# Kernel optimization log

Measured on AMD Instinct MI355X. Metric: run time of the kernel, lower is better.

Reference implementation:

```python
import math
import jax, jax.numpy as jnp
from jax import lax
import numpy as np

D_MODEL = 2048
BATCH = 4
SEQ = 2048
DEPTH = 2

N_EVEN = (DEPTH + 1) // 2
N_ODD = DEPTH // 2

NSA_HEADS = 8
NSA_GROUPS = 2
NSA_HPG = NSA_HEADS // NSA_GROUPS
NSA_DIM = 128
CMP_LEN = 32
CMP_STRIDE = 16
SEL_LEN = 64
N_SELECT = 8
WINDOW = 512

DIFF_HEADS = 8
DIFF_QK = 64
DIFF_V = 2 * DIFF_QK

RET_HEADS = 8
RET_QK = 256
RET_V = 512
RET_CHUNK = 128
ROPE_BASE = 10000.0

D_FF = 5632

NUM_BUCKETS = 32
MAX_DISTANCE = 128
ATT_HEADS = NSA_HEADS + DIFF_HEADS

Q_BLOCK = 128
ALPHA = (2 * DEPTH) ** 0.25
BETA = (8 * DEPTH) ** -0.25
LN_EPS = 1e-5
NEG = -1e30

A_SPLITS = [NSA_HEADS * NSA_DIM] + [NSA_GROUPS * NSA_DIM] * 6 + [NSA_HEADS * 3, DIFF_HEADS * 2 * DIFF_QK, DIFF_HEADS * 2 * DIFF_QK, DIFF_HEADS * DIFF_V]
A_WIDTH = sum(A_SPLITS)
MIX_A_OUT = NSA_HEADS * NSA_DIM + DIFF_HEADS * DIFF_V
RET_SPLITS = [RET_HEADS * RET_QK, RET_HEADS * RET_QK, RET_HEADS * RET_V, RET_HEADS * RET_V]
RET_WIDTH = sum(RET_SPLITS)


def _split(y, sizes):
    idx = np.cumsum(sizes)[:-1].tolist()
    return jnp.split(y, idx, axis=-1)


def layer_norm(x, g, b):
    xf = x.astype(jnp.float32)
    mu = jnp.mean(xf, -1, keepdims=True)
    var = jnp.mean(jnp.square(xf - mu), -1, keepdims=True)
    return ((xf - mu) * lax.rsqrt(var + LN_EPS) * g + b).astype(x.dtype)


def swiglu(x, w_in, w_out):
    gate, up = jnp.split(x @ w_in, 2, axis=-1)
    return (jax.nn.silu(gate) * up) @ w_out


def t5_bucket(dist):
    n = jnp.maximum(dist, 0)
    max_exact = NUM_BUCKETS // 2
    nf = jnp.maximum(n, 1).astype(jnp.float32)
    large = max_exact + (jnp.log(nf / max_exact) / math.log(MAX_DISTANCE / max_exact) * (NUM_BUCKETS - max_exact)).astype(jnp.int32)
    large = jnp.minimum(large, NUM_BUCKETS - 1)
    return jnp.where(n < max_exact, n, large)


def masked_softmax(s, mask):
    return jax.nn.softmax(jnp.where(mask, s.astype(jnp.float32), NEG), axis=-1)


def compress(kv, pos, w1, w2):
    B, T, G, dh = kv.shape
    nc = (T - CMP_LEN) // CMP_STRIDE + 1
    idx = np.arange(nc)[:, None] * CMP_STRIDE + np.arange(CMP_LEN)[None, :]
    blk = kv[:, idx] + pos[:, None, :]
    blk = blk.transpose(0, 1, 3, 2, 4).reshape(B, nc, G, CMP_LEN * dh)
    return jax.nn.gelu(blk @ w1) @ w2


def cmp_to_sel_matrix(nc, ns):
    start = np.arange(nc) * CMP_STRIDE
    end = start + CMP_LEN
    s0 = np.arange(ns) * SEL_LEN
    s1 = s0 + SEL_LEN
    ov = np.clip(np.minimum(end[:, None], s1[None, :]) - np.maximum(start[:, None], s0[None, :]), 0, None)
    return (ov / CMP_LEN).astype(np.float32)


def nsa_attention(q, kc, vc, ks, vs, kw, vw, gates, bias_tab, pos_k, w1_k, w2_k, pos_v, w1_v, w2_v):
    B, T, H, dh = q.shape
    G, HPG = NSA_GROUPS, NSA_HPG
    scale = dh ** -0.5
    qg = q.reshape(B, T, G, HPG, dh)
    tpos = jnp.arange(T)
    nq = T // Q_BLOCK

    kcmp = compress(kc, pos_k, w1_k, w2_k)
    vcmp = compress(vc, pos_v, w1_v, w2_v)
    nc = kcmp.shape[1]
    blk_end = jnp.arange(nc) * CMP_STRIDE + CMP_LEN - 1
    dist = tpos[:, None] - blk_end[None, :]
    bias = bias_tab[t5_bucket(dist)].reshape(T, nc, G, HPG).transpose(2, 3, 0, 1)
    s = jnp.einsum('btghd,bcgd->bghtc', qg, kcmp) * scale + bias
    p = masked_softmax(s, dist >= 0) * (tpos >= CMP_LEN - 1).astype(jnp.float32)[:, None]
    o_cmp = jnp.einsum('bghtc,bcgd->btghd', p.astype(vcmp.dtype), vcmp).reshape(B, T, H, dh)

    ns = T // SEL_LEN
    m = jnp.asarray(cmp_to_sel_matrix(nc, ns))
    imp = jnp.einsum('bghtc,cj->bgtj', p, m)
    jblk = jnp.arange(ns)[None, :]
    tblk = (tpos // SEL_LEN)[:, None]
    forced = (jblk == 0) | (jblk == tblk) | (jblk == tblk - 1)
    score = jnp.where(jblk > tblk, -jnp.inf, jnp.where(forced, jnp.inf, imp))
    n_sel = min(N_SELECT, ns)
    _, sel = lax.top_k(score, n_sel)

    kb = ks.reshape(B, ns, SEL_LEN, G, dh).transpose(0, 3, 1, 2, 4)
    vb = vs.reshape(B, ns, SEL_LEN, G, dh).transpose(0, 3, 1, 2, 4)
    gather = jax.vmap(jax.vmap(lambda blocks, ix: blocks[ix]))
    tab_g = bias_tab.reshape(NUM_BUCKETS, G, HPG).transpose(1, 0, 2)
    gidx = jnp.arange(G)[None, :, None, None]

    def sel_block(c):
        t0 = c * Q_BLOCK
        qc = lax.dynamic_slice_in_dim(qg, t0, Q_BLOCK, axis=1)
        ic = lax.dynamic_slice_in_dim(sel, t0, Q_BLOCK, axis=2)
        kg = gather(kb, ic).reshape(B, G, Q_BLOCK, n_sel * SEL_LEN, dh)
        vg = gather(vb, ic).reshape(B, G, Q_BLOCK, n_sel * SEL_LEN, dh)
        kpos = (ic[..., None] * SEL_LEN + jnp.arange(SEL_LEN)).reshape(B, G, Q_BLOCK, n_sel * SEL_LEN)
        d = (t0 + jnp.arange(Q_BLOCK))[None, None, :, None] - kpos
        bb = tab_g[gidx, t5_bucket(d)].transpose(0, 1, 4, 2, 3)
        sc = jnp.einsum('bqghd,bgqkd->bghqk', qc, kg) * scale + bb
        pp = masked_softmax(sc, (d >= 0)[:, :, None])
        return jnp.einsum('bghqk,bgqkd->bqghd', pp.astype(vg.dtype), vg)

    o_slc = lax.map(sel_block, jnp.arange(nq)).transpose(1, 0, 2, 3, 4, 5).reshape(B, T, H, dh)

    kwp = jnp.pad(kw, ((0, 0), (WINDOW, 0), (0, 0), (0, 0)))
    vwp = jnp.pad(vw, ((0, 0), (WINDOW, 0), (0, 0), (0, 0)))
    kw_len = WINDOW + Q_BLOCK

    def win_block(c):
        t0 = c * Q_BLOCK
        qc = lax.dynamic_slice_in_dim(qg, t0, Q_BLOCK, axis=1)
        kc_ = lax.dynamic_slice_in_dim(kwp, t0, kw_len, axis=1)
        vc_ = lax.dynamic_slice_in_dim(vwp, t0, kw_len, axis=1)
        tq = t0 + jnp.arange(Q_BLOCK)
        kp = t0 - WINDOW + jnp.arange(kw_len)
        d = tq[:, None] - kp[None, :]
        mask = (d >= 0) & (d < WINDOW) & (kp >= 0)[None, :]
        bb = bias_tab[t5_bucket(d)].reshape(Q_BLOCK, kw_len, G, HPG).transpose(2, 3, 0, 1)
        sc = jnp.einsum('bqghd,bkgd->bghqk', qc, kc_) * scale + bb
        pp = masked_softmax(sc, mask)
        return jnp.einsum('bghqk,bkgd->bqghd', pp.astype(vc_.dtype), vc_)

    o_win = lax.map(win_block, jnp.arange(nq)).transpose(1, 0, 2, 3, 4, 5).reshape(B, T, H, dh)

    o = gates[..., 0:1] * o_cmp + gates[..., 1:2] * o_slc + gates[..., 2:3] * o_win
    return o.reshape(B, T, H * dh)


def diff_attention(q, k, v, bias_tab, lam, lam_init, subln_g):
    B, T, H, _, dq = q.shape
    scale = dq ** -0.5
    nq = T // Q_BLOCK
    kpos = jnp.arange(T)

    def blk(c):
        t0 = c * Q_BLOCK
        qc = lax.dynamic_slice_in_dim(q, t0, Q_BLOCK, axis=1)
        tq = t0 + jnp.arange(Q_BLOCK)
        d = tq[:, None] - kpos[None, :]
        bb = bias_tab[t5_bucket(d)].transpose(2, 0, 1)[:, None]
        s = jnp.einsum('bqhcd,bkhcd->bhcqk', qc, k) * scale + bb
        p = masked_softmax(s, d >= 0)
        a = p[:, :, 0] - lam * p[:, :, 1]
        return jnp.einsum('bhqk,bkhd->bqhd', a.astype(v.dtype), v)

    o = lax.map(blk, jnp.arange(nq)).transpose(1, 0, 2, 3, 4).reshape(B, T, H, -1)
    of = o.astype(jnp.float32)
    of = of * lax.rsqrt(jnp.mean(jnp.square(of), -1, keepdims=True) + LN_EPS) * subln_g * (1.0 - lam_init)
    return of.astype(q.dtype).reshape(B, T, H * of.shape[-1])


def hybrid_attention(x, w_in, w_out, rel_bias, cmp_pos, cmp_w1, cmp_w2, lam_q1, lam_k1, lam_q2, lam_k2, subln_g, layer_idx):
    B, T, _ = x.shape
    G = NSA_GROUPS
    (nq_, kc, vc, ks, vs, kw, vw, gt, dq_, dk_, dv_) = _split(x @ w_in, A_SPLITS)
    rg = lambda a: a.reshape(B, T, G, NSA_DIM)
    o_nsa = nsa_attention(nq_.reshape(B, T, NSA_HEADS, NSA_DIM), rg(kc), rg(vc), rg(ks), rg(vs), rg(kw), rg(vw),
                          jax.nn.sigmoid(gt.reshape(B, T, NSA_HEADS, 3)), rel_bias[:, :NSA_HEADS],
                          cmp_pos[0], cmp_w1[0], cmp_w2[0], cmp_pos[1], cmp_w1[1], cmp_w2[1])
    lam_init = 0.8 - 0.6 * math.exp(-0.3 * layer_idx)
    f32 = jnp.float32
    lam = (jnp.exp(jnp.sum(lam_q1.astype(f32) * lam_k1.astype(f32)))
           - jnp.exp(jnp.sum(lam_q2.astype(f32) * lam_k2.astype(f32))) + lam_init)
    o_diff = diff_attention(dq_.reshape(B, T, DIFF_HEADS, 2, DIFF_QK), dk_.reshape(B, T, DIFF_HEADS, 2, DIFF_QK),
                            dv_.reshape(B, T, DIFF_HEADS, DIFF_V), rel_bias[:, NSA_HEADS:], lam, lam_init, subln_g)
    return jnp.concatenate([o_nsa, o_diff], axis=-1) @ w_out


def rotary(x):
    T, d = x.shape[1], x.shape[-1]
    inv = ROPE_BASE ** (-jnp.arange(0, d, 2, dtype=jnp.float32) / d)
    ang = jnp.arange(T, dtype=jnp.float32)[:, None] * inv[None, :]
    cos = jnp.cos(ang)[None, :, None, :]
    sin = jnp.sin(ang)[None, :, None, :]
    x1, x2 = jnp.split(x.astype(jnp.float32), 2, axis=-1)
    return jnp.concatenate([x1 * cos - x2 * sin, x1 * sin + x2 * cos], axis=-1)


def retention_block(x, w_in, w_out):
    B, T, _ = x.shape
    H, dk, dv, C = RET_HEADS, RET_QK, RET_V, RET_CHUNK
    f32 = jnp.float32
    q, k, v, g = _split(x @ w_in, RET_SPLITS)
    q = rotary(q.reshape(B, T, H, dk))
    k = rotary(k.reshape(B, T, H, dk)) * dk ** -0.5
    v = v.reshape(B, T, H, dv).astype(f32)
    log_gamma = jnp.log(1.0 - 2.0 ** (-5.0 - jnp.arange(H, dtype=f32)))
    i = jnp.arange(C, dtype=f32)
    rel = i[:, None] - i[None, :]
    decay = jnp.where(rel >= 0, jnp.exp(jnp.maximum(rel, 0.0)[None] * log_gamma[:, None, None]), 0.0)
    q_decay = jnp.exp((i + 1.0)[None, :] * log_gamma[:, None])
    k_decay = jnp.exp((C - 1.0 - i)[None, :] * log_gamma[:, None])
    chunk_decay = jnp.exp(C * log_gamma)
    n = T // C

    def to_chunks(a):
        return a.reshape(B, n, C, H, a.shape[-1]).transpose(1, 0, 3, 2, 4)

    def step(state, inp):
        qc, kc, vc = inp
        inner = jnp.einsum('bhij,bhje->bhie', jnp.einsum('bhid,bhjd->bhij', qc, kc) * decay, vc)
        cross = jnp.einsum('bhid,bhde->bhie', qc, state) * q_decay[..., None]
        state = state * chunk_decay[:, None, None] + jnp.einsum('bhjd,bhje->bhde', kc * k_decay[..., None], vc)
# ... rest of the reference not shown
```

## Files before the change

kernel.hip:

```cpp
#include <hip/hip_runtime.h>
#include <hip/hip_cooperative_groups.h>
#include <cstdio>
#include <cstdint>
namespace cg = cooperative_groups;
namespace pg8 {
#define PG8_LAS __attribute__((address_space(3)))
typedef unsigned short bf16_t;
typedef short bf16x8 __attribute__((ext_vector_type(8)));
typedef float f32x4 __attribute__((ext_vector_type(4)));
typedef unsigned u32x4 __attribute__((ext_vector_type(4)));
constexpr int BM = 256, BK = 64, HALF = 128, HTB = HALF * BK * 2  , STAGE_BYTES = 8 * HTB, NXCD = 8, WGM = 8;

__host__ __device__ __forceinline__ int lds_byte(int r, int c) { const int st = (r >> 4) * 2 + (c >> 5), rr = r & 15, cc = c & 31, ob = rr * 64 + cc * 2; return st * 1024 + (ob ^ (((ob >> 9) & 1) << 5)); }
__host__ __device__ __forceinline__ void stage_rc(int b, int& R, int& C) { const int st = b / 1024, sb = b % 1024, swz = sb ^ (((sb >> 9) & 1) << 5); R = (st >> 1) * 16 + swz / 64; C = (st & 1) * 32 + (swz % 64) / 2; }
__host__ __device__ __forceinline__ int perm32(int rho) { const int n = rho >> 4, i = rho & 15; return 8 * (i >> 2) + 4 * n + (i & 3); }

struct Unit { int pm, pn; };
struct Gemm { const bf16_t* A; const bf16_t* Bt; int M, N, K; };

struct StaticOrder {
    int nM, nN, nwg, G, c;
    __host__ __device__ void init(int M, int N, int G_, int c_) { nM = M / BM; nN = N / BM; nwg = nM * nN; G = G_; c = c_; }
    __host__ __device__ bool next(int i, Unit& u) const {
        const long L = (long)i * G + c; if (L >= nwg) return false;
// ... 124 lines not shown
    S.a_ready(cur);
    if constexpr (SP2) {
        PG8_STAGE(PG8_SB(0, 0), cB, voffB); PG8_STAGE(PG8_SB(0, 1), cB + hstep, voffB); PG8_STAGE(PG8_SA(0, 0), cA, voffA); PG8_STAGE(PG8_SA(0, 1), cA + hstep, voffA);
        if (wr == 1) PG8_BAR;
        PG8_WAIT_V(2); PG8_BAR;
        PG8_STAGE(PG8_SB(1, 0), cB + kstep, voffB); PG8_STAGE(PG8_SA(1, 0), cA + kstep, voffA); PG8_STAGE(PG8_SB(1, 1), cB + hstep + kstep, voffB);
        PG8_WAIT_V(6); PG8_BAR;
    } else {
        PG8_STAGE(PG8_SB(0, 0), cB, voffB); PG8_STAGE(PG8_SA(0, 0), cA, voffA); PG8_STAGE(PG8_SB(0, 1), cB + hstep, voffB); PG8_STAGE(PG8_SA(0, 1), cA + hstep, voffA);
        if (wr == 1) PG8_BAR;
        PG8_WAIT_V(4); PG8_BAR;
        PG8_STAGE(PG8_SB(1, 0), cB + kstep, voffB); PG8_STAGE(PG8_SA(1, 0), cA + kstep, voffA); PG8_STAGE(PG8_SB(1, 1), cB + hstep + kstep, voffB);
        PG8_WAIT_V(6); PG8_BAR;
    }
    for (;;) {
        const bool has_next = S.next(ui + 1, nxt);
        const char* nA = has_next ? (const char*)g.A + (size_t)nxt.pm * tstep : cA; const char* nB = has_next ? (const char*)g.Bt + (size_t)nxt.pn * tstep : cB;
        for (int t = 0; t < nt; t += 2) {
            const bool last = (t == nt - 2);
            const char* a1 = cA + (size_t)(t + 1) * kstep;
            const char* a2 = last ? nA : cA + (size_t)(t + 2) * kstep; const char* b2 = last ? nB : cB + (size_t)(t + 2) * kstep;
            const char* a3 = a2 + kstep; const char* b3 = b2 + kstep;
            if (last && has_next) S.a_ready(nxt);
            if constexpr (SP2) {
            PG8_LDB(B0, 0, 0); PG8_LDB(B1, 0, 1); PG8_SCHED; PG8_LDA(At, 0, 0); PG8_STAGE(PG8_SA(1, 1), a1 + hstep, voffA);
            PG8_WAIT_V(8); PG8_WAIT_L(0); PG8_BAR; PG8_MMA(0, 0, At, B0); PG8_MMA(0, 1, At, B1); PG8_BAR; PG8_SCHED;
            PG8_LDA(At, 0, 1); PG8_STAGE(PG8_SB(0, 0), b2, voffB); PG8_STAGE(PG8_SB(0, 1), b2 + hstep, voffB); PG8_STAGE(PG8_SA(0, 0), a2, voffA);
            PG8_WAIT_V(8); PG8_WAIT_L(0); PG8_BAR; PG8_MMA(1, 0, At, B0); PG8_MMA(1, 1, At, B1); PG8_BAR; PG8_SCHED;
            PG8_LDB(B0, 1, 0); PG8_LDB(B1, 1, 1); PG8_SCHED; PG8_LDA(At, 1, 0); PG8_STAGE(PG8_SA(0, 1), a2 + hstep, voffA);
            PG8_WAIT_V(8); PG8_WAIT_L(0); PG8_BAR; PG8_MMA(0, 0, At, B0); PG8_MMA(0, 1, At, B1); PG8_BAR; PG8_SCHED;
            PG8_LDA(At, 1, 1); PG8_STAGE(PG8_SB(1, 0), b3, voffB); PG8_STAGE(PG8_SB(1, 1), b3 + hstep, voffB); PG8_STAGE(PG8_SA(1, 0), a3, voffA);
            PG8_WAIT_V(8); PG8_WAIT_L(0); PG8_BAR; PG8_MMA(1, 0, At, B0); PG8_MMA(1, 1, At, B1); PG8_BAR; PG8_SCHED;
            } else {
            PG8_LDB(B0, 0, 0); PG8_SCHED; PG8_LDA(At, 0, 0); PG8_STAGE(PG8_SA(1, 1), a1 + hstep, voffA);
            PG8_WAIT_L(8); PG8_BAR; PG8_WAIT_L(0); PG8_MMA(0, 0, At, B0); PG8_BAR; PG8_SCHED;
            PG8_LDB(B1, 0, 1); PG8_STAGE(PG8_SB(0, 0), b2, voffB);
            PG8_BAR; PG8_WAIT_L(0); PG8_MMA(0, 1, At, B1); PG8_BAR;
            PG8_LDA(At, 0, 1); PG8_STAGE(PG8_SA(0, 0), a2, voffA);
            PG8_BAR; PG8_WAIT_L(0); PG8_MMA(1, 0, At, B0); PG8_BAR; PG8_SCHED;
            PG8_STAGE(PG8_SB(0, 1), b2 + hstep, voffB);
            PG8_WAIT_V(6); PG8_BAR; PG8_MMA(1, 1, At, B1); PG8_BAR;
            PG8_LDB(B0, 1, 0); PG8_SCHED; PG8_LDA(At, 1, 0); PG8_STAGE(PG8_SA(0, 1), a2 + hstep, voffA);
            PG8_WAIT_L(8); PG8_BAR; PG8_WAIT_L(0); PG8_MMA(0, 0, At, B0); PG8_BAR; PG8_SCHED;
            PG8_LDB(B1, 1, 1); PG8_STAGE(PG8_SB(1, 0), b3, voffB);
            PG8_BAR; PG8_WAIT_L(0); PG8_MMA(0, 1, At, B1); PG8_BAR;
            PG8_LDA(At, 1, 1); PG8_STAGE(PG8_SA(1, 0), a3, voffA);
            PG8_BAR; PG8_WAIT_L(0); PG8_MMA(1, 0, At, B0); PG8_BAR; PG8_SCHED;
            PG8_STAGE(PG8_SB(1, 1), b3 + hstep, voffB);
            PG8_WAIT_V(6); PG8_BAR; PG8_MMA(1, 1, At, B1); PG8_BAR;
            }
        }
        if constexpr (ALIGN_EPI) { if (wr == 0) PG8_BAR; }
        if constexpr (!Epi::AFTER_DRAIN) { E(acc, cur, wr, wc, fr, fq); S.done(cur); }
        if (!has_next) break;
#pragma unroll
        for (int a = 0; a < 2; ++a)
#pragma unroll
            for (int b = 0; b < 2; ++b)
#pragma unroll
                for (int m = 0; m < 4; ++m)
#pragma unroll
                    for (int n = 0; n < 2; ++n) acc[a][b][m][n] = (f32x4){0.f, 0.f, 0.f, 0.f};
        cur = nxt; cA = nA; cB = nB; ++ui;
        if constexpr (ALIGN_EPI) { if (wr == 1) PG8_BAR; }
    }
    PG8_WAIT_V(0);
    if constexpr (!ALIGN_EPI) { if (wr == 0) PG8_BAR; }
    PG8_BAR;
    if constexpr (Epi::AFTER_DRAIN) { E.fused(acc, cur, wr, wc, fr, fq, lds, wid, lane); S.done(cur); }
#undef PG8_SA
#undef PG8_SB
#undef PG8_STAGE
#undef PG8_LDA
#undef PG8_LDB
#undef PG8_MMA
#undef PG8_WAIT_V
#undef PG8_WAIT_L
#undef PG8_BAR
#undef PG8_SCHED
}
}

constexpr int NWAVES = 8, NTHR = 512;
constexpr int BATCH = 4, T = 2048, M = BATCH * T, D = 2048, FF = 5632;
constexpr int APW = 5888;
constexpr int RPW = 12288;
constexpr int AC_Q = 0, AC_KC = 1024, AC_VC = 1280, AC_KS = 1536, AC_VS = 1792, AC_KW = 2048, AC_VW = 2304, AC_DQ = 2560, AC_DK = 3584, AC_DV = 4608, AC_GT = 5632;
constexpr float LN_EPS = 1e-5f, NEGF = -1e30f;
constexpr float ALPHA = 1.41421356237309515f;
constexpr size_t MiB = 1u << 20;
constexpr size_t WS_WFI = 0;
constexpr size_t WS_WFO = WS_WFI + 176 * MiB;
constexpr size_t WS_WAI = WS_WFO + 88 * MiB;
constexpr size_t WS_WAO = WS_WAI + 23 * MiB;
constexpr size_t WS_WRI = WS_WAO + 8 * MiB;
constexpr size_t WS_WRO = WS_WRI + 48 * MiB;
constexpr size_t WS_W1T = WS_WRO + 16 * MiB;
constexpr size_t WS_W2T = WS_W1T + 2 * MiB;
constexpr size_t WS_ROPE = WS_W2T + 1 * MiB;
constexpr size_t WS_XB = WS_ROPE + 2 * MiB;
constexpr size_t WS_XF = WS_XB + 32 * MiB;
constexpr size_t WS_Y = WS_XF + 64 * MiB;
constexpr size_t WS_H = WS_Y + 64 * MiB;
constexpr size_t WS_AP = WS_H + 88 * MiB;
constexpr size_t WS_RP = WS_AP + 92 * MiB;
constexpr size_t WS_OB = WS_RP + 192 * MiB;
constexpr size_t WS_CMP = WS_OB + 64 * MiB;
constexpr size_t WS_END = WS_CMP + 1 * MiB;
constexpr int LDS_BYTES = 147456;

#define LAS __attribute__((address_space(3)))
typedef unsigned short bf16_t;
typedef short bf16x8 __attribute__((ext_vector_type(8)));
typedef short s16x4 __attribute__((ext_vector_type(4)));
typedef float f32x4 __attribute__((ext_vector_type(4)));
typedef unsigned u32x4 __attribute__((ext_vector_type(4)));
typedef unsigned u32x2 __attribute__((ext_vector_type(2)));
typedef LAS unsigned char* ldsp;
#define LDS_WAIT() asm volatile("s_waitcnt lgkmcnt(0)" ::: "memory")
using pg8::cvt_pk_bf16;

__device__ __forceinline__ float wave_sum(float v) {
#pragma unroll
    for (int o = 1; o < 64; o <<= 1) v += __shfl_xor(v, o);
    return v;
}
__device__ __forceinline__ float bf2f(bf16_t b) { return __uint_as_float(((unsigned)b) << 16); }
__device__ __forceinline__ bf16x8 pack_bf8(const f32x4 a, const f32x4 b) { return __builtin_bit_cast(bf16x8, pg8::pack8(a, b)); }

__device__ const unsigned char T5B[116] = {0, 1, 2, 3, 4, 5, 6, 7, 8, 9, 10, 11, 12, 13, 14, 15, 16, 16, 16, 17, 17, 18, 18, 18, 19, 19, 19, 20, 20, 20, 20, 21, 21, 21, 21, 22, 22, 22, 22, 22, 23, 23, 23, 23, 23, 23,
    24, 24, 24, 24, 24, 24, 25, 25, 25, 25, 25, 25, 25, 26, 26, 26, 26, 26, 26, 26, 26, 27, 27, 27, 27, 27, 27, 27, 27, 27, 27, 28, 28, 28, 28, 28, 28, 28, 28, 28, 28, 29, 29, 29, 29, 29, 29, 29, 29, 29, 29, 29, 29,
    30, 30, 30, 30, 30, 30, 30, 30, 30, 30, 30, 30, 30, 30, 31, 31, 31};
constexpr int BT_N = 132;
__device__ __forceinline__ void fill_btab(LAS float* btab, const float* rel_bias, int head0, int nh, int tid) {
    for (int e = tid; e < nh * 129; e += NTHR) { const int h = e / 129, i = e % 129; const int bk = i < 113 ? (int)T5B[i] : 31; btab[h * BT_N + i] = rel_bias[bk * 16 + head0 + h]; }
}

__device__ __forceinline__ int map_row(int mode, int n) {
    if (mode == 1) { const int up = n >= FF, j = up ? n - FF : n; return 256 * (j >> 7) + (up ? 128 : 0) + (j & 127); }
    if (mode == 2) { return n < 2560 ? n : (n < 2584 ? AC_GT + (n - 2560) : n - 24); }
    return n;
}
__device__ __forceinline__ void transpose_item(const float* W, int K, int N, bf16_t* WT, int mode, LAS float* scr, int item, int lane) {
    const int nblk = (N + 63) >> 6, kb = item / nblk, nb = item - kb * nblk, k0 = 64 * kb, n0 = 64 * nb;
    const int c4 = 4 * (lane & 15);
#pragma unroll 4
    for (int i = 0; i < 16; ++i) { const int r = 4 * i + (lane >> 4);
        f32x4 v = {0.f, 0.f, 0.f, 0.f};
        if (n0 + c4 + 3 < N) v = *(const f32x4*)(W + (size_t)(k0 + r) * N + n0 + c4);
        LAS float* s = scr + r * 65 + c4; s[0] = v.x; s[1] = v.y; s[2] = v.z; s[3] = v.w; }
    LDS_WAIT();
    const int c = lane & 7;
#pragma unroll
    for (int j = 0; j < 8; ++j) { const int n = (lane >> 3) + 8 * j; const LAS float* s = scr + (8 * c) * 65 + n;
        u32x4 o; o.x = cvt_pk_bf16(s[0], s[65]); o.y = cvt_pk_bf16(s[130], s[195]); o.z = cvt_pk_bf16(s[260], s[325]); o.w = cvt_pk_bf16(s[390], s[455]);
        if (n0 + n < N) *(u32x4*)(WT + (size_t)map_row(mode, n0 + n) * K + k0 + 8 * c) = o; }
    LDS_WAIT();
}
__device__ __forceinline__ void transpose_mat(const float* W, int K, int N, bf16_t* WT, int mode, LAS float* scr, int gw, int ngw, int lane) {
    const int nitems = (K >> 6) * ((N + 63) >> 6);
    for (int it = gw; it < nitems; it += ngw) transpose_item(W, K, N, WT, mode, scr, it, lane);
}

__device__ __forceinline__ void ln_phase(const float* Y, const float* gain, const float* bias, float* xf, bf16_t* xb, int gw, int ngw, int lane) {
    f32x4 g[8], bb[8];
#pragma unroll
    for (int j = 0; j < 8; ++j) { g[j] = *(const f32x4*)(gain + 4 * lane + 256 * j); bb[j] = *(const f32x4*)(bias + 4 * lane + 256 * j); }
    for (int row = gw; row < M; row += ngw) {
        const float* yr = Y + (size_t)row * D + 4 * lane;
        f32x4 v[8]; float s = 0.f;
#pragma unroll
        for (int j = 0; j < 8; ++j) { v[j] = *(const f32x4*)(yr + 256 * j); s += (v[j].x + v[j].y) + (v[j].z + v[j].w); }
        const float mean = wave_sum(s) * (1.f / D); float s2 = 0.f;
#pragma unroll
        for (int j = 0; j < 8; ++j) { v[j] = v[j] - mean; s2 += (v[j].x * v[j].x + v[j].y * v[j].y) + (v[j].z * v[j].z + v[j].w * v[j].w); }
        const float rstd = __builtin_amdgcn_rsqf(wave_sum(s2) * (1.f / D) + LN_EPS);
#pragma unroll
        for (int j = 0; j < 8; ++j) { const f32x4 o = v[j] * rstd * g[j] + bb[j];
            *(f32x4*)(xf + (size_t)row * D + 4 * lane + 256 * j) = o;
            if (xb) { u32x2 w; w.x = cvt_pk_bf16(o.x, o.y); w.y = cvt_pk_bf16(o.z, o.w); *(u32x2*)(xb + (size_t)row * D + 4 * lane + 256 * j) = w; } }
    }
}

template <int ROWS, int ROWBYTES>
__device__ __forceinline__ void stage_rows(ldsp dst, int dstride, const bf16_t* src, size_t pitch, int tid) {
    constexpr int CPR = ROWBYTES / 16, TOT = ROWS * CPR, IT = TOT / NTHR, U = IT < 4 ? IT : 4;
    static_assert(TOT % NTHR == 0 && IT % U == 0, "stage_rows geometry");
#pragma unroll 1
    for (int i0 = 0; i0 < IT; i0 += U) {
        u32x4 v[U];
#pragma unroll
        for (int u = 0; u < U; ++u) { const int idx = tid + (i0 + u) * NTHR, r = idx / CPR, c = idx - r * CPR; v[u] = *(const u32x4*)(src + (size_t)r * pitch + c * 8); }
// ... 238 lines not shown
            if (!((uni >> j) & 1u)) continue;
            __syncthreads();
            stage_rows<64, 256>(Ksh, DKS, AP + (size_t)(b * T + 64 * j) * APW + AC_KS + grp * 128, APW, tid);
            stage_rows<64, 256>(Vsh, DVS, AP + (size_t)(b * T + 64 * j) * APW + AC_VS + grp * 128, APW, tid);
            __syncthreads();
            const unsigned mine = (mysel >> j) & 1u;
            if (__ballot(mine) == 0ull) continue;
            nsa_stream_tile<1>(64 * j, tq, mine, Ksh, Vsh, bt, qf, m, l, ot, fr, g, lane);
        }
        l += __shfl_xor(l, 16); l += __shfl_xor(l, 32);
        const float sc = gate[1] / l;
#pragma unroll
        for (int nb = 0; nb < 8; ++nb) res[nb] = res[nb] + ot[nb] * sc;
    }
    {
        float m = NEGF, l = 0.f;
#pragma unroll
        for (int nb = 0; nb < 8; ++nb) ot[nb] = (f32x4){0.f, 0.f, 0.f, 0.f};
        const int kt_lo = max(0, (t0 - 511) >> 6);
        for (int kt = kt_lo; kt <= tblk; ++kt) {
            __syncthreads();
            stage_rows<64, 256>(Ksh, DKS, AP + (size_t)(b * T + 64 * kt) * APW + AC_KW + grp * 128, APW, tid);
            stage_rows<64, 256>(Vsh, DVS, AP + (size_t)(b * T + 64 * kt) * APW + AC_VW + grp * 128, APW, tid);
            __syncthreads();
            nsa_stream_tile<2>(64 * kt, tq, 1u, Ksh, Vsh, bt, qf, m, l, ot, fr, g, lane);
        }
        l += __shfl_xor(l, 16); l += __shfl_xor(l, 32);
        const float sc = gate[2] / l;
#pragma unroll
        for (int nb = 0; nb < 8; ++nb) res[nb] = res[nb] + ot[nb] * sc;
    }
    bf16_t* orow = OB + (size_t)(b * T + tq) * D + head * 128;
#pragma unroll
    for (int nb = 0; nb < 8; ++nb) { u32x2 w; w.x = cvt_pk_bf16(res[nb][0], res[nb][1]); w.y = cvt_pk_bf16(res[nb][2], res[nb][3]); *(u32x2*)(orow + 16 * nb + 4 * g) = w; }
}

constexpr int RKS = 528, RVS = 1056;
static_assert(64 * RKS + 64 * RVS <= 131072, "ret lds");
__device__ __forceinline__ void ret_item(int b, int h, int qb, const bf16_t* RP, bf16_t* OB, ldsp lds, int tid, int wave, int lane) {
    const int fr = lane & 15, g = lane >> 4;
    ldsp Ksh = lds, Vsh = lds + 64 * RKS;
    const int t0 = 128 * qb, tq = t0 + 16 * wave + fr, tqmax = t0 + 16 * wave + 15;
    const size_t rowq = (size_t)(b * T + tq) * RPW;
    bf16x8 qf[8];
#pragma unroll
    for (int ks = 0; ks < 8; ++ks) qf[ks] = *(const bf16x8*)(RP + rowq + h * 256 + 32 * ks + 8 * g);
    f32x4 ot[32];
#pragma unroll
    for (int nb = 0; nb < 32; ++nb) ot[nb] = (f32x4){0.f, 0.f, 0.f, 0.f};
    const float lg2 = log2f(1.0f - exp2f(-5.0f - (float)h));
    const int ntile = 2 * qb + 2;
    for (int kt = 0; kt < ntile; ++kt) {
        __syncthreads();
        stage_rows<64, 512>(Ksh, RKS, RP + (size_t)(b * T + 64 * kt) * RPW + 2048 + h * 256, RPW, tid);
        stage_rows<64, 1024>(Vsh, RVS, RP + (size_t)(b * T + 64 * kt) * RPW + 4096 + h * 512, RPW, tid);
        __syncthreads();
        if (64 * kt > tqmax) continue;
        f32x4 st[4];
        qk_tile<8>(st, Ksh, RKS, qf, fr, g);
#pragma unroll
        for (int a = 0; a < 4; ++a)
#pragma unroll
            for (int j = 0; j < 4; ++j) { const int kpos = 64 * kt + 32 * (a >> 1) + 8 * g + 4 * (a & 1) + j, d = tq - kpos;
                st[a][j] = d >= 0 ? st[a][j] * exp2f((float)d * lg2) : 0.f; }
        pv_tile<32>(ot, Vsh, RVS, pack_bf8(st[0], st[1]), pack_bf8(st[2], st[3]), lane);
    }
    float s = 0.f;
#pragma unroll
    for (int nb = 0; nb < 32; ++nb) s += (ot[nb][0] + ot[nb][1]) + (ot[nb][2] + ot[nb][3]);
    s += __shfl_xor(s, 16); s += __shfl_xor(s, 32);
    const float mu = s * (1.f / 512.f); float s2 = 0.f;
#pragma unroll
    for (int nb = 0; nb < 32; ++nb) { ot[nb] = ot[nb] - mu; s2 += (ot[nb][0] * ot[nb][0] + ot[nb][1] * ot[nb][1]) + (ot[nb][2] * ot[nb][2] + ot[nb][3] * ot[nb][3]); }
    s2 += __shfl_xor(s2, 16); s2 += __shfl_xor(s2, 32);
    const float rstd = __builtin_amdgcn_rsqf(s2 * (1.f / 512.f) + LN_EPS);
    const bf16_t* grow = RP + rowq + 8192 + h * 512;
    bf16_t* orow = OB + (size_t)(b * T + tq) * 4096 + h * 512;
#pragma unroll
    for (int nb = 0; nb < 32; ++nb) { const u32x2 gr = *(const u32x2*)(grow + 16 * nb + 4 * g);
        const float g0 = __uint_as_float(gr.x << 16), g1 = __uint_as_float(gr.x & 0xffff0000u), g2 = __uint_as_float(gr.y << 16), g3 = __uint_as_float(gr.y & 0xffff0000u);
        u32x2 w; w.x = cvt_pk_bf16(ot[nb][0] * rstd * g0, ot[nb][1] * rstd * g1); w.y = cvt_pk_bf16(ot[nb][2] * rstd * g2, ot[nb][3] * rstd * g3); *(u32x2*)(orow + 16 * nb + 4 * g) = w; }
}

struct Args { const float* in[18]; float* out; unsigned char* ws; };
__global__ void __launch_bounds__(NTHR, 2) fwd_megakernel(Args args) {
    extern __shared__ __attribute__((aligned(16))) unsigned char lds_raw[];
    cg::grid_group grid = cg::this_grid();
    ldsp lds = (ldsp)lds_raw;
    const int G = gridDim.x, bx = blockIdx.x, ngw = G * NWAVES;
#define PHASE_IDS() int tid = threadIdx.x; asm volatile("" : "+v"(tid)); const int lane = tid & 63, wave = __builtin_amdgcn_readfirstlane(tid >> 6), gw = bx * NWAVES + wave; (void)lane; (void)gw;
#define OPQ(p) ({ auto _p = (p); asm volatile("" : "+s"(_p)); _p; })
#define WSP(TY, off) ((TY*)(OPQ(args.ws) + (off)))
#define INP(i) ((const float*)OPQ(args.in[i]))
#define x_in INP(0)
#define ffn_w_in INP(1)
#define ffn_w_out INP(2)
#define ln_gain INP(3)
#define ln_bias INP(4)
#define rel_bias INP(5)
#define a_w_in INP(6)
#define a_w_out INP(7)
#define cmp_pos INP(8)
#define cmp_w1 INP(9)
#define cmp_w2 INP(10)
#define ret_w_in INP(16)
#define ret_w_out INP(17)
#define WFI WSP(bf16_t, WS_WFI)
#define WFO WSP(bf16_t, WS_WFO)
#define WAI WSP(bf16_t, WS_WAI)
#define WAO WSP(bf16_t, WS_WAO)
#define WRI WSP(bf16_t, WS_WRI)
#define WRO WSP(bf16_t, WS_WRO)
#define W1T WSP(bf16_t, WS_W1T)
#define W2T WSP(bf16_t, WS_W2T)
#define ROPE_C WSP(float, WS_ROPE)
#define ROPE_S WSP(float, WS_ROPE + (size_t)T * 128 * 4)
#define XB WSP(bf16_t, WS_XB)
#define XF WSP(float, WS_XF)
#define Y WSP(float, WS_Y)
#define HB WSP(bf16_t, WS_H)
#define AP WSP(bf16_t, WS_AP)
#define RP WSP(bf16_t, WS_RP)
#define OB WSP(bf16_t, WS_OB)
#define CMP WSP(bf16_t, WS_CMP)

    {
        PHASE_IDS();
        LAS float* scr = (LAS float*)(lds + wave * 16640);
        for (int f = 0; f < 4; ++f) {
            transpose_mat(ffn_w_in + (size_t)f * D * 2 * FF, D, 2 * FF, WFI + (size_t)f * 2 * FF * D, 1, scr, gw, ngw, lane);
            transpose_mat(ffn_w_out + (size_t)f * FF * D, FF, D, WFO + (size_t)f * D * FF, 0, scr, gw, ngw, lane);
        }
        transpose_mat(a_w_in, D, 5656, WAI, 2, scr, gw, ngw, lane);
        transpose_mat(a_w_out, D, D, WAO, 0, scr, gw, ngw, lane);
        transpose_mat(ret_w_in, D, RPW, WRI, 0, scr, gw, ngw, lane);
        transpose_mat(ret_w_out, 4096, D, WRO, 0, scr, gw, ngw, lane);
        for (int kv = 0; kv < 2; ++kv) {
            transpose_mat(cmp_w1 + (size_t)kv * 4096 * 128, 4096, 128, W1T + (size_t)kv * 128 * 4096, 0, scr, gw, ngw, lane);
            transpose_mat(cmp_w2 + (size_t)kv * 128 * 128, 128, 128, W2T + (size_t)kv * 128 * 128, 0, scr, gw, ngw, lane);
        }
        const size_t gt = (size_t)bx * NTHR + tid, ngt = (size_t)G * NTHR;
        { bf16_t* wai = WAI; for (size_t i = gt; i < (size_t)(APW - 5656) * D / 8; i += ngt) *(u32x4*)(wai + (size_t)5656 * D + i * 8) = (u32x4){0u, 0u, 0u, 0u}; }
        { const float* xi = x_in; bf16_t* xb = XB; for (size_t i = gt; i < (size_t)M * D / 4; i += ngt) { const f32x4 v = *(const f32x4*)(xi + i * 4); u32x2 w; w.x = cvt_pk_bf16(v.x, v.y); w.y = cvt_pk_bf16(v.z, v.w); *(u32x2*)(xb + i * 4) = w; } }
        float* rc = ROPE_C; float* rs = ROPE_S;
        for (size_t i = gt; i < (size_t)T * 128; i += ngt) { const int t = (int)(i >> 7), j = (int)(i & 127);
            const float inv = powf(10000.0f, -(float)j * (1.0f / 128.0f)); const float ang = (float)t * inv;
            const double rev = (double)ang * 0.15915494309189535; const float frac = (float)(rev - floor(rev));
            rc[i] = __builtin_amdgcn_cosf(frac); rs[i] = __builtin_amdgcn_sinf(frac); }
    }
    grid.sync();

    pg8::StaticOrder S;
    for (int li = 0; li < 2; ++li) {
        for (int sub = 0; sub < 3; ++sub) {
            const bf16_t* rA; const bf16_t* rB; int rK; float rsc;
            if (sub != 1) {
                const int f = li * 2 + (sub == 2 ? 1 : 0);
                { pg8::Gemm gm{XB, WFI + (size_t)f * 2 * FF * D, M, 2 * FF, D}; S.init(M, 2 * FF, G, bx); pg8::EpiSwiGLU E{HB, FF};

#ifndef NO_G1
 pg8::gemm_phase<pg8::EpiSwiGLU, pg8::StaticOrder, true, true>(lds, gm, S, E);
#endif
 }
                grid.sync();
                rA = HB; rB = WFO + (size_t)f * D * FF; rK = FF; rsc = 0.5f;
            } else if (li == 0) {
                { pg8::Gemm gm{XB, WAI, M, APW, D}; S.init(M, APW, G, bx); pg8::EpiPlain E{AP, APW};

#ifndef NO_G2
 pg8::gemm_phase<pg8::EpiPlain, pg8::StaticOrder, true, true>(lds, gm, S, E);
#endif
 }
                grid.sync();
                { PHASE_IDS();
#ifndef NO_CMP
                for (int it = bx; it < 128; it += G) compress_item(it, AP, cmp_pos, W1T, W2T, CMP, lds, tid, wave, lane);
#endif
                {
                    float lam;
                    { const float a = wave_sum(INP(11)[lane] * INP(12)[lane]), c = wave_sum(INP(13)[lane] * INP(14)[lane]); lam = expf(a) - expf(c) + 0.2f; }
                    __syncthreads();
                    fill_btab((LAS float*)(lds + 64 * DKS + 64 * DVS), rel_bias, 8, 8, tid);
                    __syncthreads();
                    for (int it = bx; it < 256; it += G) { const int bh = it >> 3, s8 = it & 7, b = bh >> 3, h = bh & 7;
#ifndef NO_DIFF
                        diff_item(b, h, s8, AP, OB, INP(15), lam, lds + 0, tid, wave, lane);
                        diff_item(b, h, 15 - s8, AP, OB, INP(15), lam, lds + 0, tid, wave, lane);
#endif
                    }
                }
                }
                grid.sync();
                { PHASE_IDS();
                __syncthreads();
                fill_btab((LAS float*)(lds + NS_BT), rel_bias, 0, 8, tid);
                __syncthreads();
                for (int it = bx; it < 256; it += G) { const int bg = it >> 5, s32 = it & 31, b = bg >> 1, grp = bg & 1;
#ifndef NO_NSA
                    nsa_item(b, grp, s32, AP, CMP, OB, lds, tid, wave, lane);
                    nsa_item(b, grp, 63 - s32, AP, CMP, OB, lds, tid, wave, lane);
#endif
                }
                }
                grid.sync();
                rA = OB; rB = WAO; rK = D; rsc = 1.0f;
            } else {
                { pg8::Gemm gm{XB, WRI, M, RPW, D}; S.init(M, RPW, G, bx); pg8::EpiRet E{RP, RPW, ROPE_C, ROPE_S, T};

#ifndef NO_G3
 pg8::gemm_phase<pg8::EpiRet, pg8::StaticOrder, true, true>(lds, gm, S, E);
#endif
 }
                grid.sync();
                { PHASE_IDS();
                for (int it = bx; it < 256; it += G) { const int bh = it >> 3, s8 = it & 7, b = bh >> 3, h = bh & 7;
#ifndef NO_RET
                    ret_item(b, h, s8, RP, OB, lds, tid, wave, lane);
                    ret_item(b, h, 15 - s8, RP, OB, lds, tid, wave, lane);
#endif
                }
                }
                grid.sync();
                rA = OB; rB = WRO; rK = 4096; rsc = 1.0f;
            }
            { pg8::Gemm gm{rA, rB, M, D, rK}; S.init(M, D, G, bx); const float* rres = (li == 0 && sub == 0) ? x_in : (const float*)XF; pg8::EpiResid E{Y, rres, D, ALPHA, rsc};

#ifndef NO_G4
 pg8::gemm_phase<pg8::EpiResid, pg8::StaticOrder, false, true>(lds, gm, S, E);
#endif
 }
            grid.sync();
            const bool last = (li == 1 && sub == 2);
            { PHASE_IDS();
            ln_phase(Y, ln_gain + (size_t)(li * 3 + sub) * D, ln_bias + (size_t)(li * 3 + sub) * D, last ? args.out : (float*)XF, last ? (bf16_t*)nullptr : (bf16_t*)XB, gw, ngw, lane); }
            if (!last) grid.sync();
        }
    }
}

extern "C" void kernel_launch(void* const* d_in, const int* in_sizes, int n_in, void* d_out, int out_size, void* d_ws, size_t ws_size, hipStream_t stream) {
    static int grid = 0;
    if (grid == 0) {
        if (n_in != 18 || out_size != M * D || ws_size < WS_END) { fprintf(stderr, "kernel_launch: unexpected shapes (n_in %d out %d ws %zu)\n", n_in, out_size, ws_size); grid = -1; return; }
        int dev = 0, cus = 0, per_cu = 0;
        hipGetDevice(&dev); hipDeviceGetAttribute(&cus, hipDeviceAttributeMultiprocessorCount, dev);
        if (hipFuncSetAttribute((const void*)fwd_megakernel, hipFuncAttributeMaxDynamicSharedMemorySize, LDS_BYTES) != hipSuccess) { fprintf(stderr, "kernel_launch: hipFuncSetAttribute failed\n"); grid = -1; return; }
        if (hipOccupancyMaxActiveBlocksPerMultiprocessor(&per_cu, (const void*)fwd_megakernel, NTHR, LDS_BYTES) != hipSuccess || per_cu < 1) { fprintf(stderr, "kernel_launch: occupancy query %d\n", per_cu); per_cu = 1; }
        (void)hipGetLastError();
        grid = cus * 1;
        if (grid > 256) grid = 256;
    }
    if (grid < 0) return;
    Args a{};
    for (int i = 0; i < 18; ++i) a.in[i] = (const float*)d_in[i];
    a.out = (float*)d_out; a.ws = (unsigned char*)d_ws;
    void* kargs[] = {&a};
    hipError_t e = hipLaunchCooperativeKernel((const void*)fwd_megakernel, dim3(grid), dim3(NTHR), kargs, LDS_BYTES, stream);
    if (e != hipSuccess) fprintf(stderr, "kernel_launch: cooperative launch failed: %s (grid %d)\n", hipGetErrorString(e), grid);
}
```

Baseline: 4.214 ms.

## Replace cooperative grid.sync with hierarchical per-XCD atomic barrier

Swaps every cooperative-groups grid.sync for a custom two-level barrier. Blocks first arrive on a counter for their own XCD, then one representative per XCD arrives on a top-level counter, and a generation word is released back down. The aim is to cut cross-die atomic traffic and barrier latency across the roughly dozen grid-wide syncs per forward pass. In exchange it adds a per-launch memset of the control region, a spin timeout/escape path, and a dependence on the XCC-id hardware register and on correct memory fences.

```diff
diff --git a/kernel.hip b/kernel.hip
--- a/kernel.hip
+++ b/kernel.hip
@@ -230,6 +230,7 @@
 }
 
 constexpr int NWAVES = 8, NTHR = 512;
+constexpr int LDS_BYTES_C = 147456, LDS_BYTES = LDS_BYTES_C;
 constexpr int BATCH = 4, T = 2048, M = BATCH * T, D = 2048, FF = 5632;
 constexpr int APW = 5888;
 constexpr int RPW = 12288;
@@ -254,8 +255,10 @@
 constexpr size_t WS_RP = WS_AP + 92 * MiB;
 constexpr size_t WS_OB = WS_RP + 192 * MiB;
 constexpr size_t WS_CMP = WS_OB + 64 * MiB;
-constexpr size_t WS_END = WS_CMP + 1 * MiB;
-constexpr int LDS_BYTES = 147456;
+constexpr size_t WS_CTL = WS_CMP + 1 * MiB;
+constexpr size_t WS_END = WS_CTL + 1 * MiB;
+constexpr int MISC_OFF = LDS_BYTES_C - 64;
+
 
 #define LAS __attribute__((address_space(3)))
 typedef unsigned short bf16_t;
@@ -660,12 +663,84 @@
         u32x2 w; w.x = cvt_pk_bf16(ot[nb][0] * rstd * g0, ot[nb][1] * rstd * g1); w.y = cvt_pk_bf16(ot[nb][2] * rstd * g2, ot[nb][3] * rstd * g3); *(u32x2*)(orow + 16 * nb + 4 * g) = w; }
 }
 
+#define XB_TMO      128
+#define XB_XCNT(j)  (256  + 64 * (j))
+#define XB_XSUB(j)  (1280 + 64 * (j))
+#define XB_XGEN(j)  (2304 + 64 * (j))
+#define XB_TOP      3328
+#define XB_TOPGEN   3392
+#define XCD_BAR_WORDS 3456
+#define XB_SPIN_CAP (1u << 18)
+
+__device__ __forceinline__ unsigned xb_ld(unsigned* p)              { return __hip_atomic_load(p, __ATOMIC_RELAXED, __HIP_MEMORY_SCOPE_AGENT); }
+__device__ __forceinline__ unsigned xb_add(unsigned* p, unsigned v) { return __hip_atomic_fetch_add(p, v, __ATOMIC_RELAXED, __HIP_MEMORY_SCOPE_AGENT); }
+__device__ __forceinline__ unsigned xb_xcc_id() { return (unsigned)__builtin_amdgcn_s_getreg((3 << 11) | 20) & 0xFu; }
+#define XB_SPIN(cond, bar) do { unsigned _sp = 0; while (cond) { __builtin_amdgcn_s_sleep(1); \
+    if ((++_sp & 255u) == 0u) { if (xb_ld(&(bar)[XB_TMO])) break; if (_sp > XB_SPIN_CAP) { atomicAdd(&(bar)[XB_TMO], 1u); break; } } } } while (0)
+
+struct XcdBarrier {
+    unsigned* bar; unsigned x;
+    volatile LAS unsigned* st;
+};
+
+__device__ __forceinline__ XcdBarrier xcd_barrier_post(unsigned* bar, volatile LAS unsigned* st) {
+    XcdBarrier b; b.bar = bar; b.x = xb_xcc_id(); b.st = st;
+    if (threadIdx.x == 0) (void)xb_add(&bar[XB_XCNT(b.x)], 1u);
+    return b;
+}
+__device__ __forceinline__ void xcd_barrier_complete(unsigned* bar, unsigned x, unsigned& nloc, unsigned& nx) {
+    const unsigned G = gridDim.x * gridDim.y * gridDim.z;
+    unsigned sum, cnt, mine, sp = 0u;
+    for (;;) {
+        sum = 0u; cnt = 0u; mine = 0u;
+#pragma unroll
+        for (unsigned j = 0; j < 16; ++j) { const unsigned c = xb_ld(&bar[XB_XCNT(j)]); sum += c; cnt += (c > 0u) ? 1u : 0u; mine = (j == x) ? c : mine; }
+        if (sum == G) break;
+        __builtin_amdgcn_s_sleep(1);
+        if ((++sp & 255u) == 0u) { if (xb_ld(&bar[XB_TMO])) break; if (sp > XB_SPIN_CAP) { atomicAdd(&bar[XB_TMO], 1u); break; } }
+    }
+    nloc = mine > 0u ? mine : 1u; nx = cnt > 0u ? cnt : 1u;
+}
+
+__device__ __forceinline__ void xcd_barrier(const XcdBarrier& b) {
+    asm volatile("s_waitcnt vmcnt(0)" ::: "memory");
+    __syncthreads();
+    if (threadIdx.x == 0) {
+        unsigned* bar = b.bar;
+        __builtin_amdgcn_s_waitcnt(0);
+        unsigned nloc = b.st[0], nx = b.st[1];
+        if (nloc == 0u) { xcd_barrier_complete(bar, b.x, nloc, nx); b.st[0] = nloc; b.st[1] = nx; }
+        const unsigned old = xb_add(&bar[XB_XSUB(b.x)], 1u);
+        const unsigned gen = old / nloc;
+        if (old + 1u == (gen + 1u) * nloc) {
+            __builtin_amdgcn_fence(__ATOMIC_RELEASE, "agent");
+            asm volatile("s_waitcnt vmcnt(0)" ::: "memory");
+            const unsigned og = xb_add(&bar[XB_TOP], 1u);
+            const unsigned tg = og / nx;
+            if (og + 1u == (tg + 1u) * nx) xb_add(&bar[XB_TOPGEN], 1u);
+            else XB_SPIN(xb_ld(&bar[XB_TOPGEN]) == tg, bar);
+            __builtin_amdgcn_fence(__ATOMIC_ACQUIRE, "agent");
+            xb_add(&bar[XB_XGEN(b.x)], 1u);
+            asm volatile("s_waitcnt vmcnt(0)" ::: "memory");
+        } else {
+            XB_SPIN(xb_ld(&bar[XB_XGEN(b.x)]) == gen, bar);
+            __builtin_amdgcn_fence(__ATOMIC_ACQUIRE, "agent");
+            asm volatile("s_waitcnt vmcnt(0)" ::: "memory");
+        }
+    }
+    __syncthreads();
+}
+
 struct Args { const float* in[18]; float* out; unsigned char* ws; };
 __global__ void __launch_bounds__(NTHR, 2) fwd_megakernel(Args args) {
     extern __shared__ __attribute__((aligned(16))) unsigned char lds_raw[];
     cg::grid_group grid = cg::this_grid();
     ldsp lds = (ldsp)lds_raw;
     const int G = gridDim.x, bx = blockIdx.x, ngw = G * NWAVES;
+    { volatile LAS unsigned* misc = (volatile LAS unsigned*)(lds + MISC_OFF); if (threadIdx.x < 16) misc[threadIdx.x] = 0u; }
+    __syncthreads();
+    const XcdBarrier xbar = xcd_barrier_post((unsigned*)(args.ws + WS_CTL), (volatile LAS unsigned*)(lds + MISC_OFF));
+#define GSYNC() xcd_barrier(xbar)
 #define PHASE_IDS() int tid = threadIdx.x; asm volatile("" : "+v"(tid)); const int lane = tid & 63, wave = __builtin_amdgcn_readfirstlane(tid >> 6), gw = bx * NWAVES + wave; (void)lane; (void)gw;
 #define OPQ(p) ({ auto _p = (p); asm volatile("" : "+s"(_p)); _p; })
 #define WSP(TY, off) ((TY*)(OPQ(args.ws) + (off)))
@@ -740,7 +815,7 @@
  pg8::gemm_phase<pg8::EpiSwiGLU, pg8::StaticOrder, true, true>(lds, gm, S, E);
 #endif
  }
-                grid.sync();
+                GSYNC();
                 rA = HB; rB = WFO + (size_t)f * D * FF; rK = FF; rsc = 0.5f;
             } else if (li == 0) {
                 { pg8::Gemm gm{XB, WAI, M, APW, D}; S.init(M, APW, G, bx); pg8::EpiPlain E{AP, APW};
@@ -749,7 +824,7 @@
  pg8::gemm_phase<pg8::EpiPlain, pg8::StaticOrder, true, true>(lds, gm, S, E);
 #endif
  }
-                grid.sync();
+                GSYNC();
                 { PHASE_IDS();
 #ifndef NO_CMP
                 for (int it = bx; it < 128; it += G) compress_item(it, AP, cmp_pos, W1T, W2T, CMP, lds, tid, wave, lane);
@@ -768,7 +843,7 @@
                     }
                 }
                 }
-                grid.sync();
+                GSYNC();
                 { PHASE_IDS();
                 __syncthreads();
                 fill_btab((LAS float*)(lds + NS_BT), rel_bias, 0, 8, tid);
@@ -780,7 +855,7 @@
 #endif
                 }
                 }
-                grid.sync();
+                GSYNC();
                 rA = OB; rB = WAO; rK = D; rsc = 1.0f;
             } else {
                 { pg8::Gemm gm{XB, WRI, M, RPW, D}; S.init(M, RPW, G, bx); pg8::EpiRet E{RP, RPW, ROPE_C, ROPE_S, T};
@@ -789,7 +864,7 @@
  pg8::gemm_phase<pg8::EpiRet, pg8::StaticOrder, true, true>(lds, gm, S, E);
 #endif
  }
-                grid.sync();
+                GSYNC();
                 { PHASE_IDS();
                 for (int it = bx; it < 256; it += G) { const int bh = it >> 3, s8 = it & 7, b = bh >> 3, h = bh & 7;
 #ifndef NO_RET
@@ -798,7 +873,7 @@
 #endif
                 }
                 }
-                grid.sync();
+                GSYNC();
                 rA = OB; rB = WRO; rK = 4096; rsc = 1.0f;
             }
             { pg8::Gemm gm{rA, rB, M, D, rK}; S.init(M, D, G, bx); const float* rres = (li == 0 && sub == 0) ? x_in : (const float*)XF; pg8::EpiResid E{Y, rres, D, ALPHA, rsc};
@@ -807,11 +882,11 @@
  pg8::gemm_phase<pg8::EpiResid, pg8::StaticOrder, false, true>(lds, gm, S, E);
 #endif
  }
-            grid.sync();
+            GSYNC();
             const bool last = (li == 1 && sub == 2);
             { PHASE_IDS();
             ln_phase(Y, ln_gain + (size_t)(li * 3 + sub) * D, ln_bias + (size_t)(li * 3 + sub) * D, last ? args.out : (float*)XF, last ? (bf16_t*)nullptr : (bf16_t*)XB, gw, ngw, lane); }
-            if (!last) grid.sync();
+            if (!last) GSYNC();
         }
     }
 }
@@ -829,6 +904,7 @@
         if (grid > 256) grid = 256;
     }
     if (grid < 0) return;
+    if (hipMemsetAsync((char*)d_ws + WS_CTL, 0, 16384, stream) != hipSuccess) { fprintf(stderr, "kernel_launch: memset failed\n"); return; }
     Args a{};
     for (int i = 0; i < 18; ++i) a.in[i] = (const float*)d_in[i];
     a.out = (float*)d_out; a.ws = (unsigned char*)d_ws;
```

Result: faster. 3.851 ms (-8.6%).
